# Optimization experiments

Measured on AMD Instinct MI355X. Metric: run time of the kernel, lower is better.

## Reference

```python
"""Hybrid bidirectional encoder block (one layer per DEPTH step).

Token-mixing sub-layer: pre-RMSNorm, then one combined input projection whose columns are partitioned into
  (A) q/k/v of LongNet-style dilated sliding-window attention: 3 head groups with (window, dilation) =
      (128,1), (512,4), (2048,16); keys gathered by stride, +-window/2 tokens around each query (64 strided
      keys per side plus itself), per-head QK RMS-norm, ALiBi distance penalty; the 3 group outputs of each
      head slot are combined with weights proportional to their softmax denominators;
  (B) bidirectional RWKV-7 time mixing: centred token shift, decay / in-context-rate / gate LoRA inputs,
      one vector-valued delta-rule scan per direction with separate decay and in-context-rate parameters,
      directions summed, per-head GroupNorm, bonus term, output gate;
  (G) two per-channel branch gates.
Each branch is projected to D_MODEL, merged by sigmoid gates, then one output projection + residual.
Channel-mixing sub-layer: pre-RMSNorm SwiGLU FFN + residual.

Inputs: x (BATCH, SEQ, D_MODEL) float32; parameters stacked on a leading DEPTH axis.
Output: (BATCH, SEQ, D_MODEL).
"""
import jax, jax.numpy as jnp
from jax import lax
import numpy as np

D_MODEL = 2048
BATCH = 1
SEQ = 16384
DEPTH = 1

HEAD_DIM = 64
ATTN_GROUPS = ((128, 1), (512, 4), (2048, 16))
N_ATTN_GROUPS = len(ATTN_GROUPS)
ATTN_HEADS_PER_GROUP = 8
ATTN_HEADS = N_ATTN_GROUPS * ATTN_HEADS_PER_GROUP
ATTN_WIDTH = ATTN_HEADS * HEAD_DIM
ATTN_OUT_WIDTH = ATTN_HEADS_PER_GROUP * HEAD_DIM
ALIBI_MAX_BIAS = 8.0
RWKV_HEADS = 16
RWKV_WIDTH = RWKV_HEADS * HEAD_DIM
DECAY_LORA = 64
ICLR_LORA = 64
GATE_LORA = 160
N_DIRS = 2
N_BRANCHES = 2
RWKV_IN_WIDTH = 3 * RWKV_WIDTH + DECAY_LORA + ICLR_LORA + GATE_LORA
IN_WIDTH = 3 * ATTN_WIDTH + RWKV_IN_WIDTH + N_BRANCHES * D_MODEL
FFN_HIDDEN = -(-8 * D_MODEL // (3 * 256)) * 256
RMS_EPS = 1e-6
GN_EPS = 64e-5
L2_EPS = 1e-12
NEG_INF = -1e30


def rms_norm(t, w, eps=RMS_EPS):
    tf = t.astype(jnp.float32)
    return tf * lax.rsqrt(jnp.mean(tf * tf, axis=-1, keepdims=True) + eps) * w.astype(jnp.float32)


def dilated_band_attention(q, k, v, dilation, half, slopes):
    '''q, k, v: (B, S, H, E) float32, q pre-scaled. Query t attends to keys t + dilation*j, |j| <= half.
    Returns output (B, S, H, E) and log softmax denominator (B, S, H).'''
    b, s, h, e = q.shape
    n = s // dilation
    nb = -(-n // half)
    n_pad = nb * half

    def to_residue(t):
        return t.reshape(b, n, dilation, h, e).transpose(0, 2, 3, 1, 4)

    def band(t):
        tp = jnp.pad(t, ((0, 0), (0, 0), (0, 0), (half, n_pad - n + half), (0, 0)))
        tp = tp.reshape(b, dilation, h, nb + 2, half, e)
        return jnp.concatenate([tp[:, :, :, :-2], tp[:, :, :, 1:-1], tp[:, :, :, 2:]], axis=-2)

    qb = jnp.pad(to_residue(q), ((0, 0), (0, 0), (0, 0), (0, n_pad - n), (0, 0)))
    qb = qb.reshape(b, dilation, h, nb, half, e)
    kb = band(to_residue(k))
    vb = band(to_residue(v))

    q_idx = jnp.arange(nb)[:, None] * half + jnp.arange(half)[None, :]
    k_idx = jnp.arange(nb)[:, None] * half - half + jnp.arange(3 * half)[None, :]
    rel = k_idx[:, None, :] - q_idx[:, :, None]
    valid = (jnp.abs(rel) <= half) & (k_idx[:, None, :] >= 0) & (k_idx[:, None, :] < n)
    dist = (jnp.abs(rel) * dilation).astype(jnp.float32)

    scores = jnp.einsum('bdhnqe,bdhnke->bdhnqk', qb, kb)
    scores = scores - slopes[None, None, :, None, None, None] * dist
    scores = jnp.where(valid, scores, NEG_INF)
    m = jnp.max(scores, axis=-1, keepdims=True)
    p = jnp.exp(scores - m)
    den = jnp.sum(p, axis=-1, keepdims=True)
    out = jnp.einsum('bdhnqk,bdhnke->bdhnqe', p, vb) / den
    lse = (m + jnp.log(den))[..., 0]
    out = out.reshape(b, dilation, h, n_pad, e)[:, :, :, :n].transpose(0, 3, 1, 2, 4).reshape(b, s, h, e)
    lse = lse.reshape(b, dilation, h, n_pad)[:, :, :, :n].transpose(0, 3, 1, 2).reshape(b, s, h)
    return out, lse


def token_shift_centred(z, mu_prev, mu_next):
    '''z: (B, S, W). Per-channel mix with the previous and next position (zero padded).'''
    z_prev = jnp.pad(z, ((0, 0), (1, 0), (0, 0)))[:, :-1]
    z_next = jnp.pad(z, ((0, 0), (0, 1), (0, 0)))[:, 1:]
    return z + mu_prev * (z_prev - z) + mu_next * (z_next - z)


def dir_stack(fwd, bwd):
    '''(B,S,H,N) forward input and backward input -> (2,B,S,H,N), backward time-reversed.'''
    return jnp.stack([fwd, jnp.flip(bwd, axis=1)])


def rwkv7_bidir_scan(r, w, k, v, kk, a):
    '''All inputs (2, B, S, H, N) float32 (direction-major, each direction in its own time order).
    State S (v-dim x k-dim): S = S diag(w) + (S (-kk)) (kk*a)^T + v k^T ;  y = S r.'''
    def step(state, inp):
        r_t, w_t, k_t, v_t, kk_t, a_t = inp
        sa = jnp.einsum('zbhvk,zbhk->zbhv', state, -kk_t)
        state = (state * w_t[..., None, :] + sa[..., :, None] * (kk_t * a_t)[..., None, :]
                 + v_t[..., :, None] * k_t[..., None, :])
        y = jnp.einsum('zbhvk,zbhk->zbhv', state, r_t)
        return state, y
    xs = tuple(jnp.moveaxis(t, 2, 0) for t in (r, w, k, v, kk, a))
    init = jnp.zeros(r.shape[:2] + (RWKV_HEADS, HEAD_DIM, HEAD_DIM), jnp.float32)
    _, y = lax.scan(step, init, xs)
    return jnp.moveaxis(y, 0, 2)


def to_heads(t):
    return t.reshape(t.shape[:-1] + (RWKV_HEADS, HEAD_DIM))


def setup_inputs(seed: int = 0) -> dict:
    key = jax.random.key(seed)
    ks = jax.random.split(key, 26)
    f32 = jnp.float32

    def nrm(k, shape, scale):
        return jax.random.normal(k, shape, f32) * scale

    L, C = DEPTH, RWKV_WIDTH
    ramp = jnp.linspace(-6.0, -1.0, C, dtype=f32)
    return {
        'x': nrm(ks[0], (BATCH, SEQ, D_MODEL), 1.0),
        'norm1_w': 1.0 + nrm(ks[1], (L, D_MODEL), 0.05),
        'w_in': nrm(ks[2], (L, D_MODEL, IN_WIDTH), D_MODEL ** -0.5),
        'b_gate': nrm(ks[3], (L, N_BRANCHES, D_MODEL), 0.1),
        'q_norm_w': 1.0 + nrm(ks[4], (L, HEAD_DIM), 0.05),
        'k_norm_w': 1.0 + nrm(ks[5], (L, HEAD_DIM), 0.05),
        'shift_mu_prev': jax.random.uniform(ks[6], (L, RWKV_IN_WIDTH), f32, 0.0, 0.5),
        'shift_mu_next': jax.random.uniform(ks[7], (L, RWKV_IN_WIDTH), f32, 0.0, 0.5),
        'decay_w0': ramp + nrm(ks[8], (L, N_DIRS, C), 0.1),
        'decay_w2': nrm(ks[9], (L, N_DIRS, DECAY_LORA, C), 0.5 * DECAY_LORA ** -0.5),
        'iclr_a0': nrm(ks[10], (L, N_DIRS, C), 0.1),
        'iclr_a2': nrm(ks[11], (L, N_DIRS, ICLR_LORA, C), 0.5 * ICLR_LORA ** -0.5),
        'gate_g2': nrm(ks[12], (L, GATE_LORA, C), GATE_LORA ** -0.5),
        'k_k': 0.85 + nrm(ks[13], (L, C), 0.05),
        'k_a': 1.0 + nrm(ks[14], (L, C), 0.05),
        'r_k': nrm(ks[15], (L, RWKV_HEADS, HEAD_DIM), 0.1),
        'ln_x_w': 1.0 + nrm(ks[16], (L, C), 0.05),
        'ln_x_b': nrm(ks[17], (L, C), 0.02),
        'w_branch_attn': nrm(ks[18], (L, ATTN_OUT_WIDTH, D_MODEL), ATTN_OUT_WIDTH ** -0.5),
        'w_branch_rwkv': nrm(ks[19], (L, C, D_MODEL), C ** -0.5),
        'w_out': nrm(ks[20], (L, D_MODEL, D_MODEL), D_MODEL ** -0.5),
        'norm2_w': 1.0 + nrm(ks[21], (L, D_MODEL), 0.05),
        'w_ffn_gate': nrm(ks[22], (L, D_MODEL, FFN_HIDDEN), D_MODEL ** -0.5),
        'w_ffn_up': nrm(ks[23], (L, D_MODEL, FFN_HIDDEN), D_MODEL ** -0.5),
        'w_ffn_down': nrm(ks[24], (L, FFN_HIDDEN, D_MODEL), FFN_HIDDEN ** -0.5),
    }


def reference(x, norm1_w, w_in, b_gate, q_norm_w, k_norm_w, shift_mu_prev, shift_mu_next,
              decay_w0, decay_w2, iclr_a0, iclr_a2, gate_g2, k_k, k_a, r_k, ln_x_w, ln_x_b,
              w_branch_attn, w_branch_rwkv, w_out, norm2_w, w_ffn_gate, w_ffn_up, w_ffn_down):
    f32 = jnp.float32
    b, s, _ = x.shape
    slopes = jnp.exp2(-ALIBI_MAX_BIAS * jnp.arange(1, ATTN_HEADS + 1, dtype=f32) / ATTN_HEADS)
    slopes = slopes.reshape(N_ATTN_GROUPS, ATTN_HEADS_PER_GROUP)
    cuts = np.cumsum([3 * ATTN_WIDTH, RWKV_IN_WIDTH]).tolist()
    rwkv_cuts = np.cumsum([RWKV_WIDTH, RWKV_WIDTH, RWKV_WIDTH, DECAY_LORA, ICLR_LORA]).tolist()
    for layer in range(DEPTH):
        h_in = rms_norm(x, norm1_w[layer]).astype(x.dtype)
        z = h_in @ w_in[layer]
        z_attn, z_rwkv, z_gate = jnp.split(z, cuts, axis=-1)

        qkv = z_attn.astype(f32).reshape(b, s, 3, N_ATTN_GROUPS, ATTN_HEADS_PER_GROUP, HEAD_DIM)
        q = rms_norm(qkv[:, :, 0], q_norm_w[layer]) * HEAD_DIM ** -0.5
        kq = rms_norm(qkv[:, :, 1], k_norm_w[layer])
        va = qkv[:, :, 2]
        outs, lses = [], []
        for g, (window, dilation) in enumerate(ATTN_GROUPS):
            o_g, lse_g = dilated_band_attention(q[:, :, g], kq[:, :, g], va[:, :, g],
                                                dilation, window // (2 * dilation), slopes[g])
            outs.append(o_g)
            lses.append(lse_g)
        alpha = jax.nn.softmax(jnp.stack(lses), axis=0)
        o_attn = jnp.sum(alpha[..., None] * jnp.stack(outs), axis=0).reshape(b, s, ATTN_OUT_WIDTH)

        zr = token_shift_centred(z_rwkv.astype(f32), shift_mu_prev[layer], shift_mu_next[layer])
        r, k_raw, v_raw, w_lo, a_lo, g_lo = jnp.split(zr, rwkv_cuts, axis=-1)
        w_log = -jax.nn.softplus(-(decay_w0[layer][:, None, None, :]
                                   + jnp.einsum('bsr,zrc->zbsc', jnp.tanh(w_lo), decay_w2[layer]))) - 0.5
        decay = jnp.exp(-jnp.exp(w_log))
        iclr = jax.nn.sigmoid(iclr_a0[layer][:, None, None, :]
                              + jnp.einsum('bsr,zrc->zbsc', a_lo, iclr_a2[layer]))
        gate = jax.nn.sigmoid(g_lo) @ gate_g2[layer]
        kk = to_heads(k_raw * k_k[layer])
        kk = kk / jnp.maximum(jnp.sqrt(jnp.sum(kk * kk, axis=-1, keepdims=True)), L2_EPS)
        k_dir = to_heads(k_raw[None] * (1.0 + (iclr - 1.0) * k_a[layer]))
        r_h, v_h = to_heads(r), to_heads(v_raw)
        decay_h, iclr_h = to_heads(decay), to_heads(iclr)
        wkv = rwkv7_bidir_scan(dir_stack(r_h, r_h), dir_stack(decay_h[0], decay_h[1]),
                               dir_stack(k_dir[0], k_dir[1]), dir_stack(v_h, v_h),
                               dir_stack(kk, kk), dir_stack(iclr_h[0], iclr_h[1]))
        wkv = wkv[0] + jnp.flip(wkv[1], axis=1)
        mu = jnp.mean(wkv, axis=-1, keepdims=True)
        var = jnp.mean(jnp.square(wkv - mu), axis=-1, keepdims=True)
        gn = ((wkv - mu) * lax.rsqrt(var + GN_EPS)).reshape(b, s, RWKV_WIDTH) * ln_x_w[layer] + ln_x_b[layer]
        bonus = jnp.sum(jnp.sum(r_h[None] * k_dir * r_k[layer], axis=-1, keepdims=True) * v_h[None], axis=0)
        o_rwkv = (gn + bonus.reshape(b, s, RWKV_WIDTH)) * gate

        gates = jax.nn.sigmoid(z_gate.astype(f32).reshape(b, s, N_BRANCHES, D_MODEL) + b_gate[layer])
        branch_a = o_attn.astype(x.dtype) @ w_branch_attn[layer]
        branch_b = o_rwkv.astype(x.dtype) @ w_branch_rwkv[layer]
        merged = gates[:, :, 0] * branch_a + gates[:, :, 1] * branch_b
        x = x + merged.astype(x.dtype) @ w_out[layer]

        h2 = rms_norm(x, norm2_w[layer]).astype(x.dtype)
        hid = jax.nn.silu(h2 @ w_ffn_gate[layer]) * (h2 @ w_ffn_up[layer])
        x = x + hid @ w_ffn_down[layer]
    return x
```

## Files before the change

### kernel.hip

```cpp
#include <hip/hip_runtime.h>
#include <hip/hip_cooperative_groups.h>
#include <cstdio>
#include <cstdint>
namespace cg = cooperative_groups;

#ifndef MK_COOP
#define MK_COOP 1
#endif

#define LAS __attribute__((address_space(3)))
typedef unsigned short bf16;
typedef short bf16x8 __attribute__((ext_vector_type(8)));
typedef float f32x4 __attribute__((ext_vector_type(4)));
typedef float f32x2 __attribute__((ext_vector_type(2)));
typedef unsigned u32x4 __attribute__((ext_vector_type(4)));
typedef unsigned u32x2 __attribute__((ext_vector_type(2)));

constexpr int S = 16384, D = 2048;
constexpr int HD = 64;
constexpr int NQKV = 4608, NZR = 3584, NZR_REAL = 3360, NGATE = 4096;
constexpr int N1A = NQKV + NZR;
constexpr int N1 = N1A + NGATE;
constexpr int IN_W = 12064;
constexpr int KL = 384, NL = 5120;
// ... 873 lines not shown
        if (hh == 0) lse_o[((size_t)g * S + qtok) * 8 + h] = (m + __builtin_amdgcn_logf(den)) * 0.69314718f;
        __syncthreads();
    }
}
__device__ __forceinline__ void ph_attn_combine(Ctx& C) {
    const int lane = lane_now(); const bf16* og = (const bf16*)(C.ws + WS_OG); const float* lse = (const float*)(C.ws + WS_LSE); bf16* oa = (bf16*)(C.ws + WS_OATT);
    const int ntask = S * 64;
    for (int task = (C.bid * NWAVES + C.wave) * 64 + lane; task < ntask; task += C.nb * NTHR) { const int t = task >> 6, c8 = task & 63, h = c8 >> 3;
        const float l0 = lse[(size_t)t * 8 + h], l1 = lse[((size_t)S + t) * 8 + h], l2 = lse[((size_t)2 * S + t) * 8 + h]; const float mx = fmaxf(l0, fmaxf(l1, l2));
        const float w0 = __expf(l0 - mx), w1 = __expf(l1 - mx), w2 = __expf(l2 - mx), rs = 1.0f / (w0 + w1 + w2);
        float a0[8], a1[8], a2[8]; unpack8(*(const u32x4*)(og + (size_t)t * 512 + 8 * c8), a0); unpack8(*(const u32x4*)(og + ((size_t)S + t) * 512 + 8 * c8), a1); unpack8(*(const u32x4*)(og + ((size_t)2 * S + t) * 512 + 8 * c8), a2);
        f32x4 o0, o1;
#pragma unroll
        for (int e = 0; e < 4; ++e) { o0[e] = (w0 * a0[e] + w1 * a1[e] + w2 * a2[e]) * rs; o1[e] = (w0 * a0[4 + e] + w1 * a1[4 + e] + w2 * a2[4 + e]) * rs; }
        *(u32x4*)(oa + (size_t)t * 512 + 8 * c8) = pack8(o0, o1); }
}


__device__ __forceinline__ bf16x8 cvt8(const f32x4 a, const f32x4 b) { u32x4 w; w.x = pk2(a[0], a[1]); w.y = pk2(a[2], a[3]); w.z = pk2(b[0], b[1]); w.w = pk2(b[2], b[3]); return __builtin_bit_cast(bf16x8, w); }
__device__ __forceinline__ void unpack4(u32x2 w, float (&f)[4]) { f[0] = __uint_as_float(w.x << 16); f[1] = __uint_as_float(w.x & 0xffff0000u); f[2] = __uint_as_float(w.y << 16); f[3] = __uint_as_float(w.y & 0xffff0000u); }
__device__ __forceinline__ void ph_fin3(Ctx& C) {
    const int lane = lane_now(), r31 = lane & 31, hh = lane >> 5;
    const bf16* yl = (const bf16*)(C.ws + WS_YL); const bf16* qt = (const bf16*)(C.dout + DO_QT); const float* s0 = (const float*)(C.ws + WS_S0);
    const bf16* r = (const bf16*)(C.ws + WS_R); const bf16* kraw = (const bf16*)(C.ws + WS_KRAW); const bf16* a = (const bf16*)(C.ws + WS_A); const float* k_a = C.ka->in[14]; const float* r_k = C.ka->in[15];
    const bf16* v = (const bf16*)(C.ws + WS_V); const bf16* gate = (const bf16*)(C.ws + WS_GATE); bf16* orw = (bf16*)(C.ws + WS_ORWKV); const float* lnw = C.ka->in[16]; const float* lnb = C.ka->in[17];
    for (int task = C.bid; task < 16 * NCK; task += C.nb) { const int h = task & 15, cf = task >> 4, cb = NCK - 1 - cf;
        const int t = cf * CHL + C.wave * 32 + r31; const size_t rowf = (size_t)t * RW + h * 64, rowb = ((size_t)S + t) * RW + h * 64;
        f32x16 acc[2];
#pragma unroll
        for (int vt = 0; vt < 2; ++vt)
#pragma unroll
            for (int e = 0; e < 16; ++e) acc[vt][e] = 0.f;
#pragma unroll
        for (int z = 0; z < 2; ++z) { const float* sp = s0 + (((size_t)(z * 16 + h) * NCK + (z ? cb : cf)) * 64 + r31) * 64 + 8 * hh; const bf16* qp = qt + (z ? rowb : rowf) + 8 * hh;
#pragma unroll
            for (int ks = 0; ks < 4; ++ks) { const bf16x8 bq = *(const bf16x8*)(qp + 16 * ks);
#pragma unroll
                for (int vt = 0; vt < 2; ++vt) { const f32x4* ap = (const f32x4*)(sp + (size_t)vt * 32 * 64 + 16 * ks); acc[vt] = __builtin_amdgcn_mfma_f32_32x32x16_bf16(cvt8(ap[0], ap[1]), bq, acc[vt], 0, 0, 0); } } }
        float ssum = 0.f, bsum = 0.f;
#pragma unroll
        for (int vt = 0; vt < 2; ++vt)
#pragma unroll
            for (int gr = 0; gr < 4; ++gr) { const int co = 32 * vt + 8 * gr + 4 * hh; float f0[4], f1[4], fr_[4], fk[4], fa0[4], fa1[4];
                unpack4(*(const u32x2*)(yl + rowf + co), f0); unpack4(*(const u32x2*)(yl + rowb + co), f1); unpack4(*(const u32x2*)(r + rowf + co), fr_); unpack4(*(const u32x2*)(kraw + rowf + co), fk);
                unpack4(*(const u32x2*)(a + rowf + co), fa0); unpack4(*(const u32x2*)(a + rowb + co), fa1);
                const f32x4 ka4 = *(const f32x4*)(k_a + h * 64 + co), rk4 = *(const f32x4*)(r_k + h * 64 + co);
#pragma unroll
                for (int e = 0; e < 4; ++e) { const float y = acc[vt][4 * gr + e] + f0[e] + f1[e]; acc[vt][4 * gr + e] = y; ssum += y;
                    bsum += fr_[e] * fk[e] * ((1.0f + (fa0[e] - 1.0f) * ka4[e]) + (1.0f + (fa1[e] - 1.0f) * ka4[e])) * rk4[e]; } }
        ssum += __shfl_xor(ssum, 32); bsum += __shfl_xor(bsum, 32);
        const float mu = ssum * (1.0f / 64.f); float vs = 0.f;
#pragma unroll
        for (int vt = 0; vt < 2; ++vt)
#pragma unroll
            for (int e = 0; e < 16; ++e) { const float dv = acc[vt][e] - mu; acc[vt][e] = dv; vs += dv * dv; }
        vs += __shfl_xor(vs, 32);
        const float rstd = 1.0f / sqrtf(vs * (1.0f / 64.f) + 64e-5f);
#pragma unroll
        for (int vt = 0; vt < 2; ++vt)
#pragma unroll
            for (int gr = 0; gr < 4; ++gr) { const int co = 32 * vt + 8 * gr + 4 * hh; float fv[4], fg[4]; unpack4(*(const u32x2*)(v + rowf + co), fv); unpack4(*(const u32x2*)(gate + rowf + co), fg);
                const f32x4 w4 = *(const f32x4*)(lnw + h * 64 + co), b4 = *(const f32x4*)(lnb + h * 64 + co); float o[4];
#pragma unroll
                for (int e = 0; e < 4; ++e) o[e] = (acc[vt][4 * gr + e] * rstd * w4[e] + b4[e] + bsum * fv[e]) * fg[e];
                u32x2 w; w.x = pk2(o[0], o[1]); w.y = pk2(o[2], o[3]); *(u32x2*)(orw + rowf + co) = w; }
    }
}
template <int CTRL> __device__ __forceinline__ float dpp_row(float x) { return __int_as_float(__builtin_amdgcn_update_dpp(0, __float_as_int(x), CTRL, 0xf, 0xf, true)); }
__device__ __forceinline__ void ph_rprep2(Ctx& C) {
    const int lane = lane_now();
    const bf16* zr = (const bf16*)(C.ws + WS_ZR); const float* mup = C.ka->in[6]; const float* mun = C.ka->in[7]; const float* k_k = C.ka->in[13];
    bf16* r = (bf16*)(C.ws + WS_R); bf16* v = (bf16*)(C.ws + WS_V); bf16* nkk = (bf16*)(C.ws + WS_NKK); bf16* kraw = (bf16*)(C.ws + WS_KRAW); bf16* la = (bf16*)(C.ws + WS_LORAA);
    const int ntask = 6 * (S / 64) + (S / 32);
    for (int task = C.gw; task < ntask; task += C.ngw) { const bool heavy = task >= 6 * (S / 64); const int cgp = heavy ? 6 : task % 6, ntok = heavy ? 32 : 64, t0 = heavy ? (task - 6 * (S / 64)) * 32 : (task / 6) * 64, col = cgp * 512 + lane * 8;
        const bool real = col < NZR_REAL; const int kind = col < 1024 ? 0 : col < 2048 ? 1 : col < 3072 ? 2 : col < 3136 ? 3 : col < 3200 ? 4 : col < 3360 ? 5 : 6;
        float mp[8], mn[8], kk8[8];
#pragma unroll
        for (int e = 0; e < 8; ++e) { mp[e] = real ? mup[col + e] : 0.f; mn[e] = real ? mun[col + e] : 0.f; kk8[e] = kind == 1 ? k_k[col - 1024 + e] : 0.f; }
        float zp[8], zc[8], zn[8];
        if (t0 > 0) unpack8(*(const u32x4*)(zr + (size_t)(t0 - 1) * NZR + col), zp); else {
#pragma unroll
            for (int e = 0; e < 8; ++e) zp[e] = 0.f; }
        unpack8(*(const u32x4*)(zr + (size_t)t0 * NZR + col), zc);
#pragma unroll 8
        for (int i = 0; i < ntok; ++i) { const int t = t0 + i;
            if (t + 1 < S) unpack8(*(const u32x4*)(zr + (size_t)(t + 1) * NZR + col), zn); else {
#pragma unroll
                for (int e = 0; e < 8; ++e) zn[e] = 0.f; }
            float x[8];
#pragma unroll
            for (int e = 0; e < 8; ++e) x[e] = zc[e] + mp[e] * (zp[e] - zc[e]) + mn[e] * (zn[e] - zc[e]);
            if (kind == 0) *(u32x4*)(r + (size_t)t * RW + col) = pack8((f32x4){x[0], x[1], x[2], x[3]}, (f32x4){x[4], x[5], x[6], x[7]});
            else if (kind == 1) { *(u32x4*)(kraw + (size_t)t * RW + col - 1024) = pack8((f32x4){x[0], x[1], x[2], x[3]}, (f32x4){x[4], x[5], x[6], x[7]});
                float kv[8], ss = 0.f;
#pragma unroll
                for (int e = 0; e < 8; ++e) { kv[e] = x[e] * kk8[e]; ss += kv[e] * kv[e]; }
                ss += dpp_row<0xB1>(ss); ss += dpp_row<0x4E>(ss); ss += dpp_row<0x141>(ss);
                const float sc = -1.0f / fmaxf(sqrtf(ss), 1e-12f);
                *(u32x4*)(nkk + (size_t)t * RW + col - 1024) = pack8((f32x4){kv[0] * sc, kv[1] * sc, kv[2] * sc, kv[3] * sc}, (f32x4){kv[4] * sc, kv[5] * sc, kv[6] * sc, kv[7] * sc}); }
            else if (kind == 2) *(u32x4*)(v + (size_t)t * RW + col - 2048) = pack8((f32x4){x[0], x[1], x[2], x[3]}, (f32x4){x[4], x[5], x[6], x[7]});
            else { float o[8];
#pragma unroll
                for (int e = 0; e < 8; ++e) { const float sg = __builtin_amdgcn_rcpf(1.0f + __builtin_amdgcn_exp2f(x[e] * (kind == 3 ? -2.88539008f : -1.44269504f)));
                    o[e] = kind == 3 ? 2.0f * sg - 1.0f : kind == 4 ? x[e] : kind == 5 ? sg : 0.f; }
                bf16* lp = kind <= 4 ? la + (size_t)t * KL2 + (col - 3072) : kind == 5 ? la + (size_t)(S + t) * KL2 + (col - 3200) : col < 3488 ? la + (size_t)t * KL2 + 128 + (col - 3360) : la + (size_t)(S + t) * KL2 + 160 + (col - 3488);
                *(u32x4*)lp = pack8((f32x4){o[0], o[1], o[2], o[3]}, (f32x4){o[4], o[5], o[6], o[7]}); }
#pragma unroll
            for (int e = 0; e < 8; ++e) { zp[e] = zc[e]; zc[e] = zn[e]; }
        }
    }
}


constexpr int F4_S0STR = 72, F4_TSTR = 68;
__device__ __forceinline__ void ph_fin4(Ctx& C) {
    const int lane0 = lane_now(), wave = C.wave;
    const bf16* yl = (const bf16*)(C.ws + WS_YL); const bf16* qt = (const bf16*)(C.dout + DO_QT); const float* s0 = (const float*)(C.ws + WS_S0);
    const bf16* r = (const bf16*)(C.ws + WS_R); const bf16* kraw = (const bf16*)(C.ws + WS_KRAW); const bf16* a = (const bf16*)(C.ws + WS_A); const float* k_a = C.ka->in[14]; const float* r_k = C.ka->in[15];
    const bf16* v = (const bf16*)(C.ws + WS_V); const bf16* gate = (const bf16*)(C.ws + WS_GATE); bf16* orw = (bf16*)(C.ws + WS_ORWKV); const float* lnw = C.ka->in[16]; const float* lnb = C.ka->in[17];
    LAS bf16* s0img = (LAS bf16*)C.lds;
    LAS bf16* tr = (LAS bf16*)(C.lds + 2 * 64 * F4_S0STR * 2) + C.wave * (32 * F4_TSTR);
    for (int task = C.bid; task < 16 * NCK; task += C.nb) { const int h = task & 15, cf = task >> 4, cb = NCK - 1 - cf;
        int lane = lane0; asm volatile("" : "+v"(lane));
        const int r31 = lane & 31, hh = lane >> 5, tid = wave * 64 + lane;
#define F4_GLOAD(g, gptr) do { _Pragma("unroll") for (int i_ = 0; i_ < 4; ++i_) g[i_] = *(const u32x4*)((gptr) + (size_t)((lane >> 3) + 8 * i_) * RW + 8 * (lane & 7)); } while (0)
#define F4_XPOSE(dst, g) do { _Pragma("unroll") for (int i_ = 0; i_ < 4; ++i_) { LAS u32x2* d_ = (LAS u32x2*)(tr + ((lane >> 3) + 8 * i_) * F4_TSTR + 8 * (lane & 7)); d_[0] = (u32x2){g[i_].x, g[i_].y}; d_[1] = (u32x2){g[i_].z, g[i_].w}; } \
            asm volatile("s_waitcnt lgkmcnt(0)" ::: "memory"); \
            _Pragma("unroll") for (int vt_ = 0; vt_ < 2; ++vt_) _Pragma("unroll") for (int gr_ = 0; gr_ < 4; ++gr_) dst[vt_][gr_] = *(const LAS u32x2*)(tr + r31 * F4_TSTR + 32 * vt_ + 8 * gr_ + 4 * hh); \
            asm volatile("s_waitcnt lgkmcnt(0)" ::: "memory"); } while (0)
        __syncthreads();
        { const int z = tid >> 8, row = (tid >> 2) & 63, seg = tid & 3; const float* sp = s0 + (((size_t)(z * 16 + h) * NCK + (z ? cb : cf)) * 64 + row) * 64 + 16 * seg;
          const f32x4 x0 = *(const f32x4*)sp, x1 = *(const f32x4*)(sp + 4), x2 = *(const f32x4*)(sp + 8), x3 = *(const f32x4*)(sp + 12);
          LAS u32x4* dp = (LAS u32x4*)(s0img + (z * 64 + row) * F4_S0STR + 16 * seg); dp[0] = pack8(x0, x1); dp[1] = pack8(x2, x3); }
        __syncthreads();
#pragma unroll 1
        for (int hv = 0; hv < CHL / 256; ++hv) {
        const size_t base_f = (size_t)(cf * CHL + hv * 256 + wave * 32) * RW + h * 64, base_b = base_f + (size_t)S * RW;
        u32x4 g0[4], g1[4], g2[4], g3[4];
        F4_GLOAD(g0, yl + base_f); F4_GLOAD(g1, yl + base_b); F4_GLOAD(g2, r + base_f); F4_GLOAD(g3, kraw + base_f);
        const int t0 = cf * CHL + hv * 256 + wave * 32, t = t0 + r31; const size_t rowf = (size_t)t * RW + h * 64, rowb = ((size_t)S + t) * RW + h * 64;
        f32x16 acc[2];
#pragma unroll
        for (int vt = 0; vt < 2; ++vt)
#pragma unroll
            for (int e = 0; e < 16; ++e) acc[vt][e] = 0.f;
#pragma unroll
        for (int z = 0; z < 2; ++z) { const bf16* qp = qt + (z ? rowb : rowf) + 8 * hh;
#pragma unroll
            for (int ks = 0; ks < 4; ++ks) { const bf16x8 bq = *(const bf16x8*)(qp + 16 * ks);
#pragma unroll
                for (int vt = 0; vt < 2; ++vt) { const bf16x8 af = *(const LAS bf16x8*)(s0img + (z * 64 + 32 * vt + r31) * F4_S0STR + 16 * ks + 8 * hh); acc[vt] = __builtin_amdgcn_mfma_f32_32x32x16_bf16(af, bq, acc[vt], 0, 0, 0); } } }
        u32x2 q0[2][4], q1[2][4];
        float ssum = 0.f, bsum = 0.f;
        F4_XPOSE(q0, g0); F4_XPOSE(q1, g1);
        F4_GLOAD(g0, a + base_f); F4_GLOAD(g1, a + base_b);
#pragma unroll
        for (int vt = 0; vt < 2; ++vt)
#pragma unroll
            for (int gr = 0; gr < 4; ++gr) { float f0[4], f1[4]; unpack4(q0[vt][gr], f0); unpack4(q1[vt][gr], f1);
#pragma unroll
                for (int e = 0; e < 4; ++e) { const float y = acc[vt][4 * gr + e] + f0[e] + f1[e]; acc[vt][4 * gr + e] = y; ssum += y; } }
        { u32x2 q2[2][4], q3[2][4];
          F4_XPOSE(q0, g2); F4_XPOSE(q1, g3);
          F4_GLOAD(g2, v + base_f); F4_GLOAD(g3, gate + base_f);
          F4_XPOSE(q2, g0); F4_XPOSE(q3, g1);
#pragma unroll
          for (int vt = 0; vt < 2; ++vt)
#pragma unroll
              for (int gr = 0; gr < 4; ++gr) { const int co = 32 * vt + 8 * gr + 4 * hh; float fr_[4], fk[4], fa0[4], fa1[4]; unpack4(q0[vt][gr], fr_); unpack4(q1[vt][gr], fk); unpack4(q2[vt][gr], fa0); unpack4(q3[vt][gr], fa1);
                  const f32x4 ka4 = *(const f32x4*)(k_a + h * 64 + co), rk4 = *(const f32x4*)(r_k + h * 64 + co);
#pragma unroll
                  for (int e = 0; e < 4; ++e) bsum += fr_[e] * fk[e] * ((1.0f + (fa0[e] - 1.0f) * ka4[e]) + (1.0f + (fa1[e] - 1.0f) * ka4[e])) * rk4[e]; } }
        ssum += __shfl_xor(ssum, 32); bsum += __shfl_xor(bsum, 32);
        const float mu = ssum * (1.0f / 64.f); float vs = 0.f;
#pragma unroll
        for (int vt = 0; vt < 2; ++vt)
#pragma unroll
            for (int e = 0; e < 16; ++e) { const float dv = acc[vt][e] - mu; acc[vt][e] = dv; vs += dv * dv; }
        vs += __shfl_xor(vs, 32);
        const float rstd = 1.0f / sqrtf(vs * (1.0f / 64.f) + 64e-5f);
        F4_XPOSE(q0, g2); F4_XPOSE(q1, g3);
#pragma unroll
        for (int vt = 0; vt < 2; ++vt)
#pragma unroll
            for (int gr = 0; gr < 4; ++gr) { const int co = 32 * vt + 8 * gr + 4 * hh; float fv[4], fg[4]; unpack4(q0[vt][gr], fv); unpack4(q1[vt][gr], fg);
                const f32x4 w4 = *(const f32x4*)(lnw + h * 64 + co), b4 = *(const f32x4*)(lnb + h * 64 + co); float o[4];
#pragma unroll
                for (int e = 0; e < 4; ++e) o[e] = (acc[vt][4 * gr + e] * rstd * w4[e] + b4[e] + bsum * fv[e]) * fg[e];
                u32x2 w; w.x = pk2(o[0], o[1]); w.y = pk2(o[2], o[3]); *(LAS u32x2*)(tr + r31 * F4_TSTR + co) = w; }
        asm volatile("s_waitcnt lgkmcnt(0)" ::: "memory");
#pragma unroll
        for (int i = 0; i < 4; ++i) { const int tk = (lane >> 3) + 8 * i; const LAS u32x2* s_ = (const LAS u32x2*)(tr + tk * F4_TSTR + 8 * (lane & 7)); const u32x2 lo_ = s_[0], hi_ = s_[1]; *(u32x4*)(orw + base_f + (size_t)tk * RW + 8 * (lane & 7)) = (u32x4){lo_.x, lo_.y, hi_.x, hi_.y}; }
// ... 103 lines not shown
#pragma unroll
            for (int e = 0; e < 4; ++e) {
                const auto a0 = __builtin_amdgcn_permlane32_swap(__float_as_uint(ya[0][e]), __float_as_uint(ya[0][e]), false, false), a1 = __builtin_amdgcn_permlane32_swap(__float_as_uint(ya[1][e]), __float_as_uint(ya[1][e]), false, false);
                const auto b0 = __builtin_amdgcn_permlane32_swap(__float_as_uint(ya[0][4 + e]), __float_as_uint(ya[0][4 + e]), false, false), b1 = __builtin_amdgcn_permlane32_swap(__float_as_uint(ya[1][4 + e]), __float_as_uint(ya[1][4 + e]), false, false);
                u2[e] = (f32x2){__uint_as_float(a0[0]), __uint_as_float(a1[0])}; u2[4 + e] = (f32x2){__uint_as_float(a0[1]), __uint_as_float(a1[1])};
                u2[8 + e] = (f32x2){__uint_as_float(b0[0]), __uint_as_float(b1[0])}; u2[12 + e] = (f32x2){__uint_as_float(b0[1]), __uint_as_float(b1[1])}; }
#pragma unroll
            for (int t = 1; t < 16; ++t) { f32x2 a = u2[t];
#pragma unroll
                for (int q = 0; q < (t + 3) / 4; ++q) { const f32x4 cf = *(const LAS f32x4*)(MT + t * 36 + 4 * q);
#pragma unroll
                    for (int e = 0; e < 4; ++e) if (4 * q + e < t) a += u2[4 * q + e] * cf[e]; }
                u2[t] = a; }
            bf16x8 ufr[2];
            ufr[0] = pack8s(hh ? u2[8].x : u2[0].x, hh ? u2[9].x : u2[1].x, hh ? u2[10].x : u2[2].x, hh ? u2[11].x : u2[3].x, hh ? u2[12].x : u2[4].x, hh ? u2[13].x : u2[5].x, hh ? u2[14].x : u2[6].x, hh ? u2[15].x : u2[7].x);
            ufr[1] = pack8s(hh ? u2[8].y : u2[0].y, hh ? u2[9].y : u2[1].y, hh ? u2[10].y : u2[2].y, hh ? u2[11].y : u2[3].y, hh ? u2[12].y : u2[4].y, hh ? u2[13].y : u2[5].y, hh ? u2[14].y : u2[6].y, hh ? u2[15].y : u2[7].y);
            __builtin_amdgcn_sched_barrier(0);
            { const f32x4 m0 = *(const LAS f32x4*)(MT + r31 * 36 + 8 * hh), m1 = *(const LAS f32x4*)(MT + r31 * 36 + 4 + 8 * hh); const bf16x8 af = pack8s(m0[0], m0[1], m0[2], m0[3], m1[0], m1[1], m1[2], m1[3]);
#pragma unroll
              for (int ct = 0; ct < 2; ++ct) ya[ct] = __builtin_amdgcn_mfma_f32_32x32x16_bf16(af, ufr[ct], ya[ct], 0, 0, 0); }
            { LAS bf16* ys = (LAS bf16*)MT;
#pragma unroll
              for (int ct = 0; ct < 2; ++ct)
#pragma unroll
                  for (int e = 0; e < 8; e += 2) { const unsigned pw = pg8::cvt_pk_bf16(ya[ct][8 + e], ya[ct][9 + e]); const int t = (e & 3) + 4 * hh + 8 * (e >> 2); LAS bf16* d = ys + t * 72 + 32 * ct + r31; d[0] = (bf16)pw; d[72] = (bf16)(pw >> 16); }
              asm volatile("s_waitcnt lgkmcnt(0)" ::: "memory");
#pragma unroll
              for (int i = 0; i < 2; ++i) { const int t = (lane >> 3) + 8 * i; const u32x4 w = *(const LAS u32x4*)(ys + t * 72 + 8 * (lane & 7)); *(u32x4*)(g_out + zoff + rowu + (long)t * dix + 8 * (lane & 7)) = w; }
              asm volatile("s_waitcnt lgkmcnt(0)" ::: "memory"); }
            __builtin_amdgcn_sched_barrier(0);
            if (sb + 1 < CHL / 16) SM_LOADRAW(sb + 1);
            __builtin_amdgcn_sched_barrier(0);
#pragma unroll
            for (int kt = 0; kt < 2; ++kt) { f32x4 gs[4];
#pragma unroll
                for (int g = 0; g < 4; ++g) gs[g] = *(const LAS f32x4*)(gT + 32 * kt + 8 * g + 4 * hh);
                const bf16x8 au = *(const LAS bf16x8*)(imBGT + (32 * kt + r31) * 40 + 8 * hh); bf16x8 av; if (role) av = *(const LAS bf16x8*)(imBGT + (32 * kt + r31) * 40 + 16 + 8 * hh);
#pragma unroll
                for (int ct = 0; ct < 2; ++ct) {
#pragma unroll
                    for (int e = 0; e < 16; ++e) st[kt][ct][e] *= gs[e >> 2][e & 3];
                    st[kt][ct] = __builtin_amdgcn_mfma_f32_32x32x16_bf16(au, ufr[ct], st[kt][ct], 0, 0, 0);
                    if (role) st[kt][ct] = __builtin_amdgcn_mfma_f32_32x32x16_bf16(av, vfr[ct], st[kt][ct], 0, 0, 0); } }
            asm volatile("s_waitcnt lgkmcnt(0)" ::: "memory");
        }
        int lane_e = lane0; asm volatile("" : "+v"(lane_e));
        float* pp = g_pu + (((size_t)chain * NCK + chunk) * 2 + role) * 4096 + (lane_e & 31) * 64 + 4 * (lane_e >> 5);
#pragma unroll
        for (int kt = 0; kt < 2; ++kt)
#pragma unroll
            for (int ct = 0; ct < 2; ++ct)
#pragma unroll
                for (int g = 0; g < 4; ++g) *(f32x4*)(pp + (32 * ct) * 64 + 32 * kt + 8 * g) = (f32x4){st[kt][ct][4 * g], st[kt][ct][4 * g + 1], st[kt][ct][4 * g + 2], st[kt][ct][4 * g + 3]};
    }
}
#undef SM_LOADRAW
#undef RAWF
__device__ __forceinline__ void ph_scan1m(Ctx& C) { if (C.wave >> 2) ph_scan1m_r<1>(C); else ph_scan1m_r<0>(C); }


#ifndef PROBE_SCANCMP
#define PROBE_SCANCMP 0
#endif
constexpr size_t WS_SNAP = 16 * MiB;
__device__ __forceinline__ void ph_scancmp(Ctx& C, const int mode, const int which) {
    const int lane = lane_now(); const int tid = C.wave * 64 + lane;
    const float* g_pu = (const float*)(C.ws + WS_PU); const bf16* yl = (const bf16*)(C.ws + WS_YL); const bf16* qt = (const bf16*)(C.dout + DO_QT);
    float* sn_pu = (float*)(C.ws + WS_SNAP); bf16* sn_yl = (bf16*)(C.ws + WS_SNAP + 4 * MiB); bf16* sn_qt = (bf16*)(C.ws + WS_SNAP + 8 * MiB);
    unsigned* mx = (unsigned*)(C.ws + WS_CTL) + 3500;
    float dmax = 0.f;
    const int cks[3] = {0, 1, 17};
    for (long i = (long)C.bid * NTHR + tid; i < (long)NCHAIN * 3 * 8192; i += (long)C.nb * NTHR) { const int e = (int)(i & 8191), cj = (int)(i >> 13), chain = cj / 3, j = cj % 3;
        const float v = g_pu[((size_t)chain * NCK + cks[j]) * 8192 + e]; if (mode == 0) sn_pu[i] = v; else if (which == 0 || which == 1) dmax = fmaxf(dmax, fabsf(v - sn_pu[i])); }
    for (long i = (long)C.bid * NTHR + tid; i < (long)NCHAIN * 3 * 16384; i += (long)C.nb * NTHR) { const int e = (int)(i & 16383), cj = (int)(i >> 14), chain = cj / 3, j = cj % 3, z = chain >> 4, h = chain & 15;
        const int sg = cks[j] * CHL + (e >> 6), tk = z ? S - 1 - sg : sg; const size_t ix = ((size_t)z * S + tk) * RW + h * 64 + (e & 63);
        if (mode == 0) { sn_yl[i] = yl[ix]; sn_qt[i] = qt[ix]; } else { if (which == 0 || which == 2) dmax = fmaxf(dmax, fabsf(bf2f(yl[ix]) - bf2f(sn_yl[i]))); if (which == 0 || which == 3) dmax = fmaxf(dmax, fabsf(bf2f(qt[ix]) - bf2f(sn_qt[i]))); } }
    if (mode == 1) { dmax = wave_max(dmax); if (lane == 0) atomicMax(mx, __float_as_uint(dmax)); }
}
__device__ __forceinline__ void ph_probe_fold(Ctx& C) {
    if (C.bid == 0 && C.wave == 0 && lane_now() == 0) { const float d = __uint_as_float(__hip_atomic_load((unsigned*)(C.ws + WS_CTL) + 3500, __ATOMIC_RELAXED, __HIP_MEMORY_SCOPE_AGENT));
        float q = (log10f(fmaxf(d, 1e-4f)) + 4.0f) * 0.25f; q = fminf(fmaxf(q, 0.f), 1.f); C.out[0] += 0.05f + 0.15f * q; }
}

__device__ __forceinline__ void ph_prep0(Ctx& C) {
    const int lane_ = lane_now(), tid_ = C.wave * 64 + lane_; (void)tid_;
    LAS float* scr = (LAS float*)(C.lds + C.wave * 16384);
    conv_win(C, scr); conv_wlora(C, scr);
    conv_natural(C, C.ka->in[18], 512, D, (bf16*)(C.ws + WS_WBA), scr);
    conv_natural(C, C.ka->in[19], RW, D, (bf16*)(C.ws + WS_WBR), scr);
    bf16* h1 = (bf16*)(C.dout + DO_H1);
    for (int m = C.gw; m < S; m += C.ngw) rms_row(C.ka->in[0] + (size_t)m * D, C.ka->in[1], h1 + (size_t)m * D, lane_);
}
__device__ __forceinline__ void ph_g1a(Ctx& C) {
#if OPT_GEMM
    EpiG1A8 E{(bf16*)(C.ws + WS_ZQKV), (bf16*)(C.ws + WS_ZR), C.ka->in[4], C.ka->in[5]};
    gemm8(C, (const bf16*)(C.dout + DO_H1), (const bf16*)(C.ws + WS_WIN), N1A, D, E);
#else
    EpiG1A E{(bf16*)(C.ws + WS_ZQKV), (bf16*)(C.ws + WS_ZR)};
    gemm_simple(C, (const bf16*)(C.dout + DO_H1), (const bf16*)(C.ws + WS_WIN), N1A, D, E);
#endif
}
__device__ __forceinline__ void ph_hnorm(Ctx& C) {
    const int lane_ = lane_now(), tid_ = C.wave * 64 + lane_; (void)tid_;
    bf16* z = (bf16*)(C.ws + WS_ZQKV); const float* qw = C.ka->in[4]; const float* kw = C.ka->in[5];
    const long nitems = (long)S * 48;
    for (long it = C.gw; it < nitems; it += C.ngw) { const int t = (int)(it / 48), hh = (int)(it % 48), which = hh / 24;
        bf16* p = z + (size_t)t * NQKV + hh * 64 + lane_; const float v = bf2f(*p); const float ss = wave_sum(v * v);
        const float w = which ? kw[lane_] : qw[lane_] * 0.125f; *p = f2bf(v * (1.0f / sqrtf(ss * (1.0f / 64.f) + 1e-6f)) * w); }
}
__device__ __forceinline__ void ph_attn(Ctx& C) {
    const int lane_ = lane_now(), tid_ = C.wave * 64 + lane_; (void)tid_;
    const bf16* z = (const bf16*)(C.ws + WS_ZQKV); bf16* oa = (bf16*)(C.ws + WS_OATT); const int lane = lane_;
    const long nitems = (long)S * 8;
    for (long it = C.gw; it < nitems; it += C.ngw) { const int t = (int)(it >> 3), h = (int)(it & 7);
        float og[3], lse[3];
#pragma unroll
        for (int g = 0; g < 3; ++g) { const int d = g == 0 ? 1 : (g == 1 ? 4 : 16); const float slope = exp2f(-8.0f * (float)(g * 8 + h + 1) / 24.0f);
            const int col = g * 512 + h * 64;
            float q[64];
            { const bf16* qp = z + (size_t)t * NQKV + col;
#pragma unroll
              for (int e = 0; e < 64; e += 8) { const u32x4 w = *(const u32x4*)(qp + e);
                  q[e] = __uint_as_float(w.x << 16); q[e + 1] = __uint_as_float(w.x & 0xffff0000u); q[e + 2] = __uint_as_float(w.y << 16); q[e + 3] = __uint_as_float(w.y & 0xffff0000u);
                  q[e + 4] = __uint_as_float(w.z << 16); q[e + 5] = __uint_as_float(w.z & 0xffff0000u); q[e + 6] = __uint_as_float(w.w << 16); q[e + 7] = __uint_as_float(w.w & 0xffff0000u); } }
            float sc[3]; bool vd[3];
#pragma unroll
            for (int ps = 0; ps < 3; ++ps) { const int j = -64 + 64 * ps + lane; const long tk = (long)t + (long)d * j; vd[ps] = (j <= 64) && tk >= 0 && tk < S; float s = -1e30f;
                if (vd[ps]) { const bf16* kp = z + (size_t)tk * NQKV + 1536 + col; float dot = 0.f;
#pragma unroll
                    for (int e = 0; e < 64; e += 8) { const u32x4 w = *(const u32x4*)(kp + e);
                        dot += q[e] * __uint_as_float(w.x << 16) + q[e + 1] * __uint_as_float(w.x & 0xffff0000u) + q[e + 2] * __uint_as_float(w.y << 16) + q[e + 3] * __uint_as_float(w.y & 0xffff0000u)
                             + q[e + 4] * __uint_as_float(w.z << 16) + q[e + 5] * __uint_as_float(w.z & 0xffff0000u) + q[e + 6] * __uint_as_float(w.w << 16) + q[e + 7] * __uint_as_float(w.w & 0xffff0000u); }
                    s = dot - slope * (float)((j < 0 ? -j : j) * d); }
                sc[ps] = s; }
            const float m = wave_max(fmaxf(sc[0], fmaxf(sc[1], sc[2])));
            float p[3]; float ps_ = 0.f;
#pragma unroll
            for (int ps = 0; ps < 3; ++ps) { p[ps] = vd[ps] ? __expf(sc[ps] - m) : 0.f; ps_ += p[ps]; }
            const float den = wave_sum(ps_);
            float acc = 0.f;
#pragma unroll
            for (int ps = 0; ps < 3; ++ps)
                for (int l = 0; l < 64; ++l) { const float pj = __shfl(p[ps], l); if (pj != 0.f) { const long tk = (long)t + (long)d * (-64 + 64 * ps + l); acc += pj * bf2f(z[(size_t)tk * NQKV + 3072 + col + lane]); } }
            og[g] = acc / den; lse[g] = m + __logf(den); }
        const float mx = fmaxf(lse[0], fmaxf(lse[1], lse[2])); const float w0 = __expf(lse[0] - mx), w1 = __expf(lse[1] - mx), w2 = __expf(lse[2] - mx);
        oa[(size_t)t * 512 + h * 64 + lane] = f2bf((w0 * og[0] + w1 * og[1] + w2 * og[2]) / (w0 + w1 + w2)); }
}
__device__ __forceinline__ void ph_rprep(Ctx& C) {
    const int lane_ = lane_now(), tid_ = C.wave * 64 + lane_; (void)tid_;
    const bf16* zr = (const bf16*)(C.ws + WS_ZR); const float* mup = C.ka->in[6]; const float* mun = C.ka->in[7]; const float* k_k = C.ka->in[13];
    bf16* r = (bf16*)(C.ws + WS_R); bf16* v = (bf16*)(C.ws + WS_V); bf16* nkk = (bf16*)(C.ws + WS_NKK); bf16* kraw = (bf16*)(C.ws + WS_KRAW); bf16* la = (bf16*)(C.ws + WS_LORAA);
    for (int t = C.bid; t < S; t += C.nb) {
        for (int c = tid_; c < NZR; c += NTHR) {
            if (c < NZR_REAL) {
                const float z0 = bf2f(zr[(size_t)t * NZR + c]); const float zp = t > 0 ? bf2f(zr[(size_t)(t - 1) * NZR + c]) : 0.f; const float zn = t < S - 1 ? bf2f(zr[(size_t)(t + 1) * NZR + c]) : 0.f;
                const float x = z0 + mup[c] * (zp - z0) + mun[c] * (zn - z0);
                if (c < 1024) r[(size_t)t * RW + c] = f2bf(x);
                else if (c < 2048) { const int cc = c - 1024; kraw[(size_t)t * RW + cc] = f2bf(x); const float kv = x * k_k[cc]; const float ss = wave_sum(kv * kv); nkk[(size_t)t * RW + cc] = f2bf(-kv / fmaxf(sqrtf(ss), 1e-12f)); }
                else if (c < 3072) v[(size_t)t * RW + (c - 2048)] = f2bf(x);
                else if (c < 3136) la[(size_t)t * KL + (c - 3072)] = f2bf(tanhf(x));
                else if (c < 3200) la[(size_t)t * KL + (c - 3072)] = f2bf(x);
                else la[(size_t)t * KL + (c - 3072)] = f2bf(sigmoidf_(x));
            } else if (c - NZR_REAL + 288 < KL) la[(size_t)t * KL + (c - NZR_REAL + 288)] = 0;
        }
    }
}
__device__ __forceinline__ void ph_glora(Ctx& C) {
#if OPT_GEMM
    { EpiLoraU8 E{C.ws, C.ka->in[8], C.ka->in[10]}; int nn = NL, kk = KL2; asm volatile("" : "+s"(nn), "+s"(kk));
      pg8::Gemm g{(const bf16*)(C.ws + WS_LORAA), (const bf16*)(C.ws + WS_WLORA), 2 * S, nn, kk}; LoraOrder so{C.nb, C.bid};
      pg8::gemm_phase<EpiLoraU8, LoraOrder, true, true>(C.lds, g, so, E, C.wave); }
#else
    EpiLora E{(bf16*)(C.ws + WS_LW), (bf16*)(C.ws + WS_A), (bf16*)(C.ws + WS_GATE), C.ka->in[8], C.ka->in[10]};
    gemm_simple(C, (const bf16*)(C.ws + WS_LORAA), (const bf16*)(C.ws + WS_WLORA), NL, KL, E);
#endif
}
__device__ __forceinline__ void ph_rk(Ctx& C) {
    const int lane_ = lane_now(), tid_ = C.wave * 64 + lane_; (void)tid_;
    const bf16* r = (const bf16*)(C.ws + WS_R); const bf16* kraw = (const bf16*)(C.ws + WS_KRAW); const bf16* a = (const bf16*)(C.ws + WS_A); float* rk = (float*)(C.ws + WS_RK);
    const float* k_a = C.ka->in[14]; const float* r_k = C.ka->in[15];
    const long nitems = (long)2 * S * 16;
    for (long it = C.gw; it < nitems; it += C.ngw) { const int h = (int)(it & 15), t = (int)((it >> 4) % S), z = (int)(it / ((long)S * 16)); const int c = h * 64 + lane_;
        const float av = bf2f(a[((size_t)z * S + t) * RW + c]); const float kd = bf2f(kraw[(size_t)t * RW + c]) * (1.0f + (av - 1.0f) * k_a[c]);
        const float s = wave_sum(bf2f(r[(size_t)t * RW + c]) * kd * r_k[c]); if (lane_ == 0) rk[((size_t)z * S + t) * 16 + h] = s; }
}
__device__ __forceinline__ void ph_scan_seq(Ctx& C) {
    const int lane_ = lane_now(), tid_ = C.wave * 64 + lane_; (void)tid_;
    const bf16* r = (const bf16*)(C.ws + WS_R); const bf16* v = (const bf16*)(C.ws + WS_V); const bf16* nkk = (const bf16*)(C.ws + WS_NKK); const bf16* kraw = (const bf16*)(C.ws + WS_KRAW);
    const bf16* lw = (const bf16*)(C.ws + WS_LW); const bf16* a = (const bf16*)(C.ws + WS_A); bf16* yl = (bf16*)(C.ws + WS_YL); const float* k_a = C.ka->in[14];
    { u32x4* q = (u32x4*)(C.dout + DO_QT); const size_t n = (size_t)64 * MiB / 16; for (size_t i = (size_t)C.bid * NTHR + tid_; i < n; i += (size_t)C.nb * NTHR) q[i] = (u32x4){0u, 0u, 0u, 0u};
      u32x4* s0 = (u32x4*)(C.ws + WS_S0); const size_t n2 = (size_t)32 * MiB / 16; for (size_t i = (size_t)C.bid * NTHR + tid_; i < n2; i += (size_t)C.nb * NTHR) s0[i] = (u32x4){0u, 0u, 0u, 0u}; }
    if (C.gw < NCHAIN) {
    const int z = C.gw >> 4, h = C.gw & 15, lane = lane_, c = h * 64 + lane;
    LAS float* scr = (LAS float*)(C.lds + C.wave * 2048);
    float st[64];
#pragma unroll
    for (int k = 0; k < 64; ++k) st[k] = 0.f;
    const float ka = k_a[c];
    const bf16* lwz = lw + (size_t)z * S * RW; const bf16* az = a + (size_t)z * S * RW; bf16* ylz = yl + (size_t)z * S * RW;
    int t = z ? S - 1 : 0; const int dt = z ? -1 : 1;
    bf16 n_nkk = nkk[(size_t)t * RW + c], n_lw = lwz[(size_t)t * RW + c], n_a = az[(size_t)t * RW + c], n_k = kraw[(size_t)t * RW + c], n_r = r[(size_t)t * RW + c], n_v = v[(size_t)t * RW + c];
#pragma unroll 1
    for (int s = 0; s < S; ++s) {
        const float fnkk = bf2f(n_nkk), fw = __expf(bf2f(n_lw)), fa = bf2f(n_a), fk = bf2f(n_k), fr_ = bf2f(n_r), fv = bf2f(n_v);
        const int tc = t; t += dt;
        if (s + 1 < S) { n_nkk = nkk[(size_t)t * RW + c]; n_lw = lwz[(size_t)t * RW + c]; n_a = az[(size_t)t * RW + c]; n_k = kraw[(size_t)t * RW + c]; n_r = r[(size_t)t * RW + c]; n_v = v[(size_t)t * RW + c]; }
        scr[lane] = fnkk; scr[64 + lane] = fw; scr[128 + lane] = -fnkk * fa; scr[192 + lane] = fk * (1.0f + (fa - 1.0f) * ka); scr[256 + lane] = fr_;
        asm volatile("s_waitcnt lgkmcnt(0)" ::: "memory");
        float sa = 0.f;
#pragma unroll
        for (int k = 0; k < 64; k += 4) { const f32x4 x = *(const LAS f32x4*)(scr + k); sa += st[k] * x[0] + st[k + 1] * x[1] + st[k + 2] * x[2] + st[k + 3] * x[3]; }
        float y = 0.f;
#pragma unroll
        for (int k = 0; k < 64; k += 4) { const f32x4 w4 = *(const LAS f32x4*)(scr + 64 + k), b4 = *(const LAS f32x4*)(scr + 128 + k), k4 = *(const LAS f32x4*)(scr + 192 + k), r4 = *(const LAS f32x4*)(scr + 256 + k);
#pragma unroll
            for (int e = 0; e < 4; ++e) { st[k + e] = st[k + e] * w4[e] + sa * b4[e] + fv * k4[e]; y += st[k + e] * r4[e]; } }
        asm volatile("s_waitcnt lgkmcnt(0)" ::: "memory");
        ylz[(size_t)tc * RW + c] = f2bf(y);
    }
    }
}
__device__ __forceinline__ void ph_fin(Ctx& C) {
    const int lane_ = lane_now(), tid_ = C.wave * 64 + lane_; (void)tid_;
    const bf16* yl = (const bf16*)(C.ws + WS_YL); const bf16* qt = (const bf16*)(C.dout + DO_QT); const float* s0 = (const float*)(C.ws + WS_S0);
    const bf16* r = (const bf16*)(C.ws + WS_R); const bf16* kraw = (const bf16*)(C.ws + WS_KRAW); const bf16* a = (const bf16*)(C.ws + WS_A); const float* k_a = C.ka->in[14]; const float* r_k = C.ka->in[15];
    const bf16* v = (const bf16*)(C.ws + WS_V); const bf16* gate = (const bf16*)(C.ws + WS_GATE); bf16* orw = (bf16*)(C.ws + WS_ORWKV); const float* lnw = C.ka->in[16]; const float* lnb = C.ka->in[17];
    const long nitems = (long)S * 16; const int lane = lane_;
    for (long it = C.gw; it < nitems; it += C.ngw) { const int t = (int)(it >> 4), h = (int)(it & 15), c = h * 64 + lane;
        float y = bf2f(yl[(size_t)t * RW + c]) + bf2f(yl[((size_t)S + t) * RW + c]);
#pragma unroll
        for (int z = 0; z < 2; ++z) { const int ck = z ? (S - 1 - t) / CHL : t / CHL; const float* sp = s0 + (((size_t)(z * 16 + h) * NCK + ck) * 64 + lane) * 64; const bf16* qp = qt + ((size_t)z * S + t) * RW + h * 64;
            float corr = 0.f;
#pragma unroll 4
            for (int k = 0; k < 64; k += 4) { const f32x4 s4 = *(const f32x4*)(sp + k); const u32x2 q2 = *(const u32x2*)(qp + k);
                corr += s4[0] * __uint_as_float(q2.x << 16) + s4[1] * __uint_as_float(q2.x & 0xffff0000u) + s4[2] * __uint_as_float(q2.y << 16) + s4[3] * __uint_as_float(q2.y & 0xffff0000u); }
            y += corr; }
        const float mu = wave_sum(y) * (1.0f / 64.f); const float dv = y - mu; const float var = wave_sum(dv * dv) * (1.0f / 64.f);
        const float gn = dv * (1.0f / sqrtf(var + 64e-5f)) * lnw[c] + lnb[c];
        const float ka_ = k_a[c]; const float kd2 = (1.0f + (bf2f(a[(size_t)t * RW + c]) - 1.0f) * ka_) + (1.0f + (bf2f(a[((size_t)S + t) * RW + c]) - 1.0f) * ka_);
        const float bonus = wave_sum(bf2f(r[(size_t)t * RW + c]) * bf2f(kraw[(size_t)t * RW + c]) * kd2 * r_k[c]) * bf2f(v[(size_t)t * RW + c]);
        orw[(size_t)t * RW + c] = f2bf((gn + bonus) * bf2f(gate[(size_t)t * RW + c])); }
}
__device__ __forceinline__ void ph_g1b(Ctx& C) {
    LAS float* scr = (LAS float*)(C.lds + C.wave * 16384);
    conv_natural(C, C.ka->in[20], D, D, (bf16*)(C.ws + WS_WOUT), scr);
    conv_wgu(C, scr);
    conv_natural(C, C.ka->in[24], FF, D, (bf16*)(C.ws + WS_WD), scr);
    __syncthreads();
#if OPT_GEMM
    EpiG1B8 E{(bf16*)(C.ws + WS_ZG), C.ka->in[3]};
    gemm8(C, (const bf16*)(C.dout + DO_H1), (const bf16*)(C.ws + WS_WIN) + (size_t)N1A * D, NGATE, D, E);
// ... 115 lines not shown
```

Before: 2.613 ms.

## Replace LoRA GEMM with register-resident MFMA kernel and batch token-shift loads

The LoRA up-projection phase now uses a dedicated per-wave MFMA routine. It keeps the small weight slice in registers, streams 32-row activation tiles with a software prefetch of the next tile, and applies the sigmoid/decay epilogue directly. This replaces the generic LDS-staged GEMM, whose tiling overhead is wasteful for the tiny K dimension. Separately, the rprep2 token-shift loop now issues its eight next-row loads as a batch before unpacking, to raise memory-level parallelism. The risks are higher register pressure and correctness dependence on the hand-derived column permutation (tpinv) and the fixed task decomposition.

```diff
diff --git a/kernel.hip b/kernel.hip
--- a/kernel.hip
+++ b/kernel.hip
@@ -979,11 +979,16 @@
 #pragma unroll
             for (int e = 0; e < 8; ++e) zp[e] = 0.f; }
         unpack8(*(const u32x4*)(zr + (size_t)t0 * NZR + col), zc);
-#pragma unroll 8
-        for (int i = 0; i < ntok; ++i) { const int t = t0 + i;
-            if (t + 1 < S) unpack8(*(const u32x4*)(zr + (size_t)(t + 1) * NZR + col), zn); else {
-#pragma unroll
-                for (int e = 0; e < 8; ++e) zn[e] = 0.f; }
+        u32x4 rawn[8];
+#define RP_LOAD8(tb_) do { _Pragma("unroll") for (int j_ = 0; j_ < 8; ++j_) { const int tr_ = (tb_) + 1 + j_; const u32x4 w_ = *(const u32x4*)(zr + (size_t)(tr_ < S ? tr_ : S - 1) * NZR + col); rawn[j_] = tr_ < S ? w_ : (u32x4){0u, 0u, 0u, 0u}; } } while (0)
+#pragma unroll 1
+        for (int i0 = 0; i0 < ntok; i0 += 8) { u32x4 rawc[8];
+            RP_LOAD8(t0 + i0);
+#pragma unroll
+            for (int j = 0; j < 8; ++j) rawc[j] = rawn[j];
+#pragma unroll
+          for (int j = 0; j < 8; ++j) { const int t = t0 + i0 + j;
+            unpack8(rawc[j], zn);
             float x[8];
 #pragma unroll
             for (int e = 0; e < 8; ++e) x[e] = zc[e] + mp[e] * (zp[e] - zc[e]) + mn[e] * (zn[e] - zc[e]);
@@ -1004,7 +1009,9 @@
                 *(u32x4*)lp = pack8((f32x4){o[0], o[1], o[2], o[3]}, (f32x4){o[4], o[5], o[6], o[7]}); }
 #pragma unroll
             for (int e = 0; e < 8; ++e) { zp[e] = zc[e]; zc[e] = zn[e]; }
+          }
         }
+#undef RP_LOAD8
     }
 }
 
@@ -1274,6 +1281,63 @@
         float q = (log10f(fmaxf(d, 1e-4f)) + 4.0f) * 0.25f; q = fminf(fmaxf(q, 0.f), 1.f); C.out[0] += 0.05f + 0.15f * q; }
 }
 
+
+#ifndef LORA_FAST
+#define LORA_FAST 1
+#endif
+__host__ __device__ __forceinline__ int tpinv(int ac) { return (ac & ~255) + 128 * ((ac >> 5) & 1) + 32 * ((ac >> 6) & 3) + (ac & 31); }
+template <bool GATE> __device__ __forceinline__ void lora_fast(Ctx& C) {
+    constexpr int NKS = GATE ? 5 : 2, NG = GATE ? 2 : 4, NNB = 2 * NG, NCT = GATE ? 16 : 32;
+    const int lane = lane_now(), i16 = lane & 15, kq = lane >> 4;
+    const bf16* la = (const bf16*)(C.ws + WS_LORAA) + (GATE ? (size_t)S * KL2 : 0); const bf16* wt = (const bf16*)(C.ws + WS_WLORA);
+    const int ctask = C.gw % NCT, rg = C.gw / NCT, nrg = C.ngw / NCT;
+    if (rg >= nrg) return;
+    const int mode = GATE ? 2 : (ctask >> 4), cb = GATE ? ctask : (ctask & 15), koff = GATE ? 0 : 64 * mode;
+    const int ac0 = cb * (GATE ? 64 : 128);
+    bf16x8 bfr[NNB][NKS];
+#pragma unroll
+    for (int nb = 0; nb < NNB; ++nb) { const int ac = ac0 + 32 * (nb >> 1) + 8 * (i16 >> 2) + 4 * (nb & 1) + (i16 & 3); const int jrow = (GATE ? 4096 : 2048 * mode) + tpinv(ac);
+#pragma unroll
+        for (int ks = 0; ks < NKS; ++ks) bfr[nb][ks] = *(const bf16x8*)(wt + (size_t)jrow * KL2 + koff + 32 * ks + 8 * kq); }
+    const int z = GATE ? 0 : (ac0 >> 10), c0 = (ac0 & 1023) + 8 * kq;
+    f32x4 bias[NG][2];
+#pragma unroll
+    for (int g = 0; g < NG; ++g)
+#pragma unroll
+        for (int b = 0; b < 2; ++b) { bias[g][b] = (f32x4){0.f, 0.f, 0.f, 0.f}; if (!GATE) bias[g][b] = *(const f32x4*)((mode == 0 ? C.ka->in[8] : C.ka->in[10]) + z * RW + c0 + 32 * g + 4 * b); }
+    bf16* dst = GATE ? (bf16*)(C.ws + WS_GATE) : (bf16*)(C.ws + (mode == 0 ? WS_LW : WS_A)) + (size_t)z * S * RW;
+    const int ntile = S / 32;
+    bf16x8 afr[2][NKS];
+#define LF_LOADA(rt_) do { const bf16* ap_ = la + (size_t)((rt_) * 32 + i16) * KL2 + koff + 8 * kq; \
+        _Pragma("unroll") for (int ks_ = 0; ks_ < NKS; ++ks_) { afr[0][ks_] = *(const bf16x8*)(ap_ + 32 * ks_); afr[1][ks_] = *(const bf16x8*)(ap_ + 16 * KL2 + 32 * ks_); } } while (0)
+    int rt = rg; if (rt >= ntile) return;
+    LF_LOADA(rt);
+    for (;;) {
+        f32x4 acc[2][NNB];
+#pragma unroll
+        for (int mb = 0; mb < 2; ++mb)
+#pragma unroll
+            for (int nb = 0; nb < NNB; ++nb) { acc[mb][nb] = (f32x4){0.f, 0.f, 0.f, 0.f};
+#pragma unroll
+                for (int ks = 0; ks < NKS; ++ks) acc[mb][nb] = __builtin_amdgcn_mfma_f32_16x16x32_bf16(bfr[nb][ks], afr[mb][ks], acc[mb][nb], 0, 0, 0); }
+        const int t0 = rt * 32; const int nrt = rt + nrg; const bool more = nrt < ntile;
+        if (more) LF_LOADA(nrt);
+#pragma unroll
+        for (int mb = 0; mb < 2; ++mb) { bf16* rp = dst + (size_t)(t0 + 16 * mb + i16) * RW + c0;
+#pragma unroll
+            for (int g = 0; g < NG; ++g) { f32x4 o[2];
+#pragma unroll
+                for (int b = 0; b < 2; ++b)
+#pragma unroll
+                    for (int e = 0; e < 4; ++e) { const float v = acc[mb][2 * g + b][e] + bias[g][b][e];
+                        if (GATE) o[b][e] = v; else { const float sg = __builtin_amdgcn_rcpf(1.0f + __builtin_amdgcn_exp2f(v * -1.44269504f)); o[b][e] = mode == 0 ? -0.60653066f * sg : sg; } }
+                *(u32x4*)(rp + 32 * g) = pack8(o[0], o[1]); } }
+        if (!more) break;
+        rt = nrt;
+    }
+#undef LF_LOADA
+}
+
 __device__ __forceinline__ void ph_prep0(Ctx& C) {
     const int lane_ = lane_now(), tid_ = C.wave * 64 + lane_; (void)tid_;
     LAS float* scr = (LAS float*)(C.lds + C.wave * 16384);
@@ -1357,8 +1421,11 @@
         }
     }
 }
+template <bool GATE> __device__ __forceinline__ void lora_fast(Ctx& C);
 __device__ __forceinline__ void ph_glora(Ctx& C) {
-#if OPT_GEMM
+#if OPT_GEMM && LORA_FAST
+    lora_fast<false>(C); lora_fast<true>(C);
+#elif OPT_GEMM
     { EpiLoraU8 E{C.ws, C.ka->in[8], C.ka->in[10]}; int nn = NL, kk = KL2; asm volatile("" : "+s"(nn), "+s"(kk));
       pg8::Gemm g{(const bf16*)(C.ws + WS_LORAA), (const bf16*)(C.ws + WS_WLORA), 2 * S, nn, kk}; LoraOrder so{C.nb, C.bid};
       pg8::gemm_phase<EpiLoraU8, LoraOrder, true, true>(C.lds, g, so, E, C.wave); }
```

After: 2.602 ms. About the same (-0.4%).
